# Performance work log

Hardware: AMD Instinct MI355X
Metric: run time of the kernel (lower is better)

Reference implementation:

```python
import math
import jax, jax.numpy as jnp
from jax import lax

D_MODEL = 1024
BATCH = 8
SEQ = 2048
DEPTH = 1
DEC_BATCH = 128
DEC_SEQ = 4

MIX_SSM = D_MODEL // 2
MIX_CONV = D_MODEL - MIX_SSM
SSM_GROUP_CH = 16
SSM_GROUPS = MIX_SSM // SSM_GROUP_CH
SSM_STATE = 64
CONV_K = 3
N_MEM = 256
XATTN_HEADS = 4
XATTN_HEAD_DIM = D_MODEL // XATTN_HEADS
D_FF = 256 * ((8 * D_MODEL // 3 + 255) // 256)
FFN_CONV_K = 3
EPS = 1e-6


F32 = jnp.float32


def rms_norm(x, g):
    xf = x.astype(F32)
    y = xf * lax.rsqrt(jnp.mean(xf * xf, axis=-1, keepdims=True) + EPS)
    return (y * g.astype(F32)).astype(x.dtype)


def causal_dwconv(x, w, prev):
    k = w.shape[0]
    t = x.shape[1]
    xp = jnp.concatenate([prev.astype(x.dtype), x], axis=1)
    y = xp[:, 0:t] * w[0]
    for j in range(1, k):
        y = y + xp[:, j:j + t] * w[j]
    return y, xp[:, t:]


def _complex_affine_combine(e1, e2):
    ar1, ai1, br1, bi1 = e1
    ar2, ai2, br2, bi2 = e2
    return (ar2 * ar1 - ai2 * ai1,
            ar2 * ai1 + ai2 * ar1,
            ar2 * br1 - ai2 * bi1 + br2,
            ar2 * bi1 + ai2 * br1 + bi2)


def s5_ssm(u, A_re, A_im, log_dt, B_re, B_im, C_re, C_im, D, s0):
    b, t, _ = u.shape
    G, P, N = SSM_GROUPS, SSM_GROUP_CH, SSM_STATE
    uf = u.astype(F32).reshape(b, t, G, P)
    dt = jnp.exp(log_dt.astype(F32))[:, None]
    lr = A_re.astype(F32)
    li = A_im.astype(F32)
    mag = jnp.exp(dt * lr)
    ph = dt * li
    ar = mag * jnp.cos(ph)
    ai = mag * jnp.sin(ph)
    den = lr * lr + li * li
    cr = ((ar - 1.0) * lr + ai * li) / den
    ci = (ai * lr - (ar - 1.0) * li) / den
    Br = B_re.astype(F32)
    Bi = B_im.astype(F32)
    bbr = cr[..., None] * Br - ci[..., None] * Bi
    bbi = cr[..., None] * Bi + ci[..., None] * Br
    bu_r = jnp.einsum('gnp,btgp->tbgn', bbr, uf)
    bu_i = jnp.einsum('gnp,btgp->tbgn', bbi, uf)
    a_r = jnp.broadcast_to(ar[None, None], (t, 1, G, N))
    a_i = jnp.broadcast_to(ai[None, None], (t, 1, G, N))
    acum_r, acum_i, s_r, s_i = lax.associative_scan(
        _complex_affine_combine, (a_r, a_i, bu_r, bu_i), axis=0)
    if s0 is not None:
        s0r = s0[0].astype(F32)[None]
        s0i = s0[1].astype(F32)[None]
        s_r, s_i = (s_r + acum_r * s0r - acum_i * s0i,
                    s_i + acum_r * s0i + acum_i * s0r)
    y = (jnp.einsum('gpn,tbgn->btgp', C_re.astype(F32), s_r)
         - jnp.einsum('gpn,tbgn->btgp', C_im.astype(F32), s_i)
         + D.astype(F32) * uf)
    return (y.reshape(b, t, MIX_SSM).astype(u.dtype),
            s_r[-1].astype(u.dtype), s_i[-1].astype(u.dtype))


def memory_kv(mem, g, w_k, w_v):
    b = mem.shape[0]
    m = rms_norm(mem, g)
    k = (m @ w_k).reshape(b, N_MEM, XATTN_HEADS, XATTN_HEAD_DIM)
    v = (m @ w_v).reshape(b, N_MEM, XATTN_HEADS, XATTN_HEAD_DIM)
    return k, v


def cross_attention(h, k, v, w_q, w_xo):
    b, t, _ = h.shape
    q = (h @ w_q).reshape(b, t, XATTN_HEADS, XATTN_HEAD_DIM)
    s = jnp.einsum('bthd,bmhd->bhtm', q, k.astype(q.dtype)).astype(F32) * (XATTN_HEAD_DIM ** -0.5)
    pr = jax.nn.softmax(s, axis=-1).astype(h.dtype)
    o = jnp.einsum('bhtm,bmhd->bthd', pr, v.astype(h.dtype)).reshape(b, t, XATTN_HEADS * XATTN_HEAD_DIM)
    return o @ w_xo


def decoder_layer(x, mem_k, mem_v, prev, p):
    b = x.shape[0]
    if prev is None:
        s0 = None
        conv_prev = jnp.zeros((b, CONV_K - 1, MIX_CONV), x.dtype)
        ffn_prev = jnp.zeros((b, FFN_CONV_K - 1, D_FF), x.dtype)
    else:
        s0 = (prev[0], prev[1])
        conv_prev, ffn_prev = prev[2], prev[3]

    h = rms_norm(x, p['norm_mix'])
    z = h @ p['w_in']
    u, xin, bg, cg = jnp.split(z, [MIX_SSM, MIX_SSM + MIX_CONV, MIX_SSM + 2 * MIX_CONV], axis=-1)
    y_ssm, s_re, s_im = s5_ssm(u, p['ssm_A_re'], p['ssm_A_im'], p['ssm_log_dt'], p['ssm_B_re'],
                               p['ssm_B_im'], p['ssm_C_re'], p['ssm_C_im'], p['ssm_D'], s0)
    y_ssm = jax.nn.gelu(y_ssm)
    y_ssm = y_ssm * jax.nn.sigmoid(y_ssm @ p['w_glu'] + p['b_glu'])
    conv_y, conv_buf = causal_dwconv(cg * xin, p['conv_w'], conv_prev)
    y_conv = bg * conv_y
    mixed = jnp.concatenate([rms_norm(y_ssm, p['norm_ssm_out']),
                             rms_norm(y_conv, p['norm_conv_out'])], axis=-1)
    x = x + mixed @ p['w_out']

    x = x + cross_attention(rms_norm(x, p['norm_xattn']), mem_k, mem_v, p['w_q'], p['w_xo'])

    h = rms_norm(x, p['norm_ffn'])
    a, ffn_buf = causal_dwconv(h @ p['w_up'], p['ffn_conv_w'], ffn_prev)
    x = x + (jax.nn.gelu(a) * (h @ p['w_gate'])) @ p['w_down']
    return x, (s_re, s_im, conv_buf, ffn_buf)


def setup_inputs(seed: int = 0) -> dict:
    key = jax.random.key(seed)
    ks = iter(jax.random.split(key, 48))
    L, D = DEPTH, D_MODEL
    G, N, P = SSM_GROUPS, SSM_STATE, SSM_GROUP_CH

    def nrm(shape, scale):
        return scale * jax.random.normal(next(ks), shape, F32)

    def gain(shape):
        return 1.0 + nrm(shape, 0.02)

    n_idx = jnp.arange(N, dtype=F32)
    return {
        "x_prompt": nrm((BATCH, SEQ, D), 1.0),
        "x_sample": nrm((DEC_BATCH, DEC_SEQ, D), 1.0),
        "mem_prompt": nrm((BATCH, N_MEM, D), 1.0),
        "cache_mem_k": nrm((L, DEC_BATCH, N_MEM, XATTN_HEADS, XATTN_HEAD_DIM), 1.0),
        "cache_mem_v": nrm((L, DEC_BATCH, N_MEM, XATTN_HEADS, XATTN_HEAD_DIM), 1.0),
        "state_ssm_re": nrm((L, DEC_BATCH, G, N), 0.1),
        "state_ssm_im": nrm((L, DEC_BATCH, G, N), 0.1),
        "state_conv": nrm((L, DEC_BATCH, CONV_K - 1, MIX_CONV), 1.0),
        "state_ffn_conv": nrm((L, DEC_BATCH, FFN_CONV_K - 1, D_FF), 1.0),
        "norm_mix": gain((L, D)),
        "w_in": nrm((L, D, MIX_SSM + 3 * MIX_CONV), D ** -0.5),
        "ssm_A_re": -0.5 + nrm((L, G, N), 0.01),
        "ssm_A_im": math.pi * n_idx + nrm((L, G, N), 0.01),
        "ssm_log_dt": jax.random.uniform(next(ks), (L, G), F32, math.log(1e-3), math.log(1e-1)),
        "ssm_B_re": nrm((L, G, N, P), (2 * P) ** -0.5),
        "ssm_B_im": nrm((L, G, N, P), (2 * P) ** -0.5),
        "ssm_C_re": nrm((L, G, P, N), (2 * N) ** -0.5),
        "ssm_C_im": nrm((L, G, P, N), (2 * N) ** -0.5),
        "ssm_D": nrm((L, G, P), 1.0),
        "w_glu": nrm((L, MIX_SSM, MIX_SSM), MIX_SSM ** -0.5),
        "b_glu": nrm((L, MIX_SSM), 0.02),
        "conv_w": nrm((L, CONV_K, MIX_CONV), CONV_K ** -0.5),
        "norm_ssm_out": gain((L, MIX_SSM)),
        "norm_conv_out": gain((L, MIX_CONV)),
        "w_out": nrm((L, D, D), D ** -0.5),
        "norm_xattn": gain((L, D)),
        "norm_mem": gain((L, D)),
        "w_q": nrm((L, D, XATTN_HEADS * XATTN_HEAD_DIM), D ** -0.5),
        "w_k": nrm((L, D, XATTN_HEADS * XATTN_HEAD_DIM), D ** -0.5),
        "w_v": nrm((L, D, XATTN_HEADS * XATTN_HEAD_DIM), D ** -0.5),
        "w_xo": nrm((L, XATTN_HEADS * XATTN_HEAD_DIM, D), D ** -0.5),
        "norm_ffn": gain((L, D)),
        "w_up": nrm((L, D, D_FF), D ** -0.5),
        "w_gate": nrm((L, D, D_FF), D ** -0.5),
        "ffn_conv_w": nrm((L, FFN_CONV_K, D_FF), FFN_CONV_K ** -0.5),
        "w_down": nrm((L, D_FF, D), D_FF ** -0.5),
        "norm_final": gain((D,)),
    }


def reference(x_prompt, x_sample, mem_prompt, cache_mem_k, cache_mem_v, state_ssm_re, state_ssm_im,
              state_conv, state_ffn_conv, norm_mix, w_in, ssm_A_re, ssm_A_im, ssm_log_dt, ssm_B_re,
              ssm_B_im, ssm_C_re, ssm_C_im, ssm_D, w_glu, b_glu, conv_w, norm_ssm_out, norm_conv_out,
              w_out, norm_xattn, norm_mem, w_q, w_k, w_v, w_xo, norm_ffn, w_up, w_gate, ffn_conv_w,
              w_down, norm_final):
    yp, ys = x_prompt, x_sample
    mk_p, mv_p, sre_p, sim_p, cb_p, fb_p = [], [], [], [], [], []
    sre_s, sim_s, cb_s, fb_s = [], [], [], []
    for l in range(DEPTH):
        p = dict(norm_mix=norm_mix[l], w_in=w_in[l], ssm_A_re=ssm_A_re[l], ssm_A_im=ssm_A_im[l],
                 ssm_log_dt=ssm_log_dt[l], ssm_B_re=ssm_B_re[l], ssm_B_im=ssm_B_im[l],
                 ssm_C_re=ssm_C_re[l], ssm_C_im=ssm_C_im[l], ssm_D=ssm_D[l], w_glu=w_glu[l],
                 b_glu=b_glu[l], conv_w=conv_w[l], norm_ssm_out=norm_ssm_out[l],
                 norm_conv_out=norm_conv_out[l], w_out=w_out[l], norm_xattn=norm_xattn[l],
                 w_q=w_q[l], w_xo=w_xo[l], norm_ffn=norm_ffn[l], w_up=w_up[l], w_gate=w_gate[l],
                 ffn_conv_w=ffn_conv_w[l], w_down=w_down[l])
        mk, mv = memory_kv(mem_prompt, norm_mem[l], w_k[l], w_v[l])
        yp, (a0, a1, a2, a3) = decoder_layer(yp, mk, mv, None, p)
        mk_p.append(mk); mv_p.append(mv)
        sre_p.append(a0); sim_p.append(a1); cb_p.append(a2); fb_p.append(a3)
        ys, (c0, c1, c2, c3) = decoder_layer(
            ys, cache_mem_k[l], cache_mem_v[l],
            (state_ssm_re[l], state_ssm_im[l], state_conv[l], state_ffn_conv[l]), p)
        sre_s.append(c0); sim_s.append(c1); cb_s.append(c2); fb_s.append(c3)
    yp = rms_norm(yp, norm_final)
    ys = rms_norm(ys, norm_final)
    return (yp, ys,
            jnp.stack(mk_p), jnp.stack(mv_p), jnp.stack(sre_p), jnp.stack(sim_p),
            jnp.stack(cb_p), jnp.stack(fb_p),
            jnp.stack(sre_s), jnp.stack(sim_s), jnp.stack(cb_s), jnp.stack(fb_s))
```

## Files before the change

kernel.hip:

```cpp
#include <hip/hip_runtime.h>
#include <hip/hip_cooperative_groups.h>
#include <cstdio>
#include <cstdint>
namespace cg = cooperative_groups;

#define LAS __attribute__((address_space(3)))
typedef unsigned short bf16_t;
typedef short bf16x8 __attribute__((ext_vector_type(8)));
typedef float f32x4 __attribute__((ext_vector_type(4)));
typedef float f32x2 __attribute__((ext_vector_type(2)));
typedef unsigned u32x4 __attribute__((ext_vector_type(4)));
typedef unsigned u32x2 __attribute__((ext_vector_type(2)));

constexpr int D = 1024, NP = 16384, NS = 512, MT = NP + NS;
constexpr int TP = 2048, TS = 4, BP = 8, BS = 128;
constexpr int NZ = 2048, MIX = 512, DFF = 2816, NUG = 2 * DFF;
constexpr int SG = 32, SP = 16, SN = 64, LCH = 64, NCH = TP / LCH;
constexpr int NMEM = 256, NH = 4, HD = 256;
constexpr float EPS = 1e-6f;
constexpr int NWAVES = 8, NTHREADS = 512;

constexpr size_t MiB = 1u << 20;
constexpr size_t WS_WIN = 0;
constexpr size_t WS_WKV = WS_WIN + 4 * MiB;
// ... 114 lines not shown
#pragma unroll
            for (int m = 0; m < 4; ++m)
#pragma unroll
                for (int n = 0; n < 2; ++n) acc[a][b][m][n] = (f32x4){0.f, 0.f, 0.f, 0.f};
    bf16x8 At[4][2], B0[2][2], B1[2][2];
    const char* cA = cur.A; const char* cB = cur.B;
    PG8_STAGE(PG8_SB(0, 0), cB, voffB); PG8_STAGE(PG8_SB(0, 1), cB + hstepB, voffB); PG8_STAGE(PG8_SA(0, 0), cA, voffA); PG8_STAGE(PG8_SA(0, 1), cA + hstepA, voffA);
    if (wr == 1) PG8_BAR;
    PG8_WAIT_V(2); PG8_BAR;
    PG8_STAGE(PG8_SB(1, 0), cB + kstep, voffB); PG8_STAGE(PG8_SA(1, 0), cA + kstep, voffA); PG8_STAGE(PG8_SB(1, 1), cB + hstepB + kstep, voffB);
    PG8_WAIT_V(6); PG8_BAR;
    for (;;) {
        const bool has_next = S.next(ui + 1, nxt);
        const char* nA = has_next ? nxt.A : cA; const char* nB = has_next ? nxt.B : cB;
        const int nt = cur.nt;
#pragma unroll 1
        for (int t = 0; t < nt; t += 2) {
            const bool last = (t == nt - 2);
            const char* a1 = cA + (size_t)(t + 1) * kstep;
            const char* a2 = last ? nA : cA + (size_t)(t + 2) * kstep; const char* b2 = last ? nB : cB + (size_t)(t + 2) * kstep;
            const char* a3 = a2 + kstep; const char* b3 = b2 + kstep;
            PG8_LDB(B0, 0, 0); PG8_LDB(B1, 0, 1); PG8_SCHED; PG8_LDA(At, 0, 0); PG8_STAGE(PG8_SA(1, 1), a1 + hstepA, voffA);
            PG8_WAIT_V(8); PG8_WAIT_L(0); PG8_BAR; PG8_MMA(0, 0, At, B0); PG8_MMA(0, 1, At, B1); PG8_BAR; PG8_SCHED;
            PG8_LDA(At, 0, 1); PG8_STAGE(PG8_SB(0, 0), b2, voffB); PG8_STAGE(PG8_SB(0, 1), b2 + hstepB, voffB); PG8_STAGE(PG8_SA(0, 0), a2, voffA);
            PG8_WAIT_V(8); PG8_WAIT_L(0); PG8_BAR; PG8_MMA(1, 0, At, B0); PG8_MMA(1, 1, At, B1); PG8_BAR; PG8_SCHED;
            PG8_LDB(B0, 1, 0); PG8_LDB(B1, 1, 1); PG8_SCHED; PG8_LDA(At, 1, 0); PG8_STAGE(PG8_SA(0, 1), a2 + hstepA, voffA);
            PG8_WAIT_V(8); PG8_WAIT_L(0); PG8_BAR; PG8_MMA(0, 0, At, B0); PG8_MMA(0, 1, At, B1); PG8_BAR; PG8_SCHED;
            PG8_LDA(At, 1, 1); PG8_STAGE(PG8_SB(1, 0), b3, voffB); PG8_STAGE(PG8_SB(1, 1), b3 + hstepB, voffB); PG8_STAGE(PG8_SA(1, 0), a3, voffA);
            PG8_WAIT_V(8); PG8_WAIT_L(0); PG8_BAR; PG8_MMA(1, 0, At, B0); PG8_MMA(1, 1, At, B1); PG8_BAR; PG8_SCHED;
        }
        if (wr == 0) PG8_BAR;
        E(acc, cur, wr, wc, fr, fq);
        if (!has_next) break;
#pragma unroll
        for (int a = 0; a < 2; ++a)
#pragma unroll
            for (int b = 0; b < 2; ++b)
#pragma unroll
                for (int m = 0; m < 4; ++m)
#pragma unroll
                    for (int n = 0; n < 2; ++n) acc[a][b][m][n] = (f32x4){0.f, 0.f, 0.f, 0.f};
        cur = nxt; cA = nA; cB = nB; ++ui;
        if (wr == 1) PG8_BAR;
    }
    PG8_WAIT_V(0);
// ... 20 lines not shown
        const int L = i * G + c, n0 = nM0 * nN0, n1 = nM1 * nN1 * ks1;
        if (L >= n0 + n1) return false;
        if (L < n0) { pg8::order_map(L, nM0, nN0, u.pm, u.pn); u.kind = 0; u.nt = nt0; u.ks = 0; u.A = A0 + (size_t)u.pm * a_pm; u.B = B0 + (size_t)u.pn * b_pn; }
        else { const int j = L - n0, ks = j % ks1, t = j / ks1; u.pm = pm1 + t % nM1; u.pn = t / nM1; u.kind = 1; u.nt = nt1; u.ks = ks;
               u.A = A1 + (size_t)u.pm * a_pm + (size_t)ks * nt1 * 128; u.B = B1 + (size_t)u.pn * b_pn + (size_t)ks * nt1 * 128; }
        return true;
    }
};

#define EPI_ROWS(...) _Pragma("unroll") for (int ai = 0; ai < 2; ++ai) _Pragma("unroll") for (int m = 0; m < 4; ++m) { const int row = u.pm * 256 + ai * 128 + wr * 64 + m * 16 + fr; \
    _Pragma("unroll") for (int bj = 0; bj < 2; ++bj) { const int col = u.pn * 256 + bj * 128 + wc * 32 + fq * 8; const f32x4 v0 = acc[ai][bj][m][0], v1 = acc[ai][bj][m][1]; __VA_ARGS__ } }

__device__ __forceinline__ u32x4 pack8(f32x4 v0, f32x4 v1) { u32x4 w; w.x = cvt_pk_bf16(v0[0], v0[1]); w.y = cvt_pk_bf16(v0[2], v0[3]); w.z = cvt_pk_bf16(v1[0], v1[1]); w.w = cvt_pk_bf16(v1[2], v1[3]); return w; }

struct EpiP1 {
    bf16_t* Z; float* outK; float* outV; bf16_t* KB; bf16_t* VT;
    __device__ __forceinline__ void operator()(Acc& acc, const Unit& u, int wr, int wc, int fr, int fq) const {
        if (u.kind == 0) {
            EPI_ROWS( *(u32x4*)(Z + (size_t)row * NZ + col) = pack8(v0, v1); )
        } else if (u.pn < 4) {
            EPI_ROWS( float* o = outK + (size_t)row * D + col; *(f32x4*)o = v0; *(f32x4*)(o + 4) = v1; *(u32x4*)(KB + (size_t)row * D + col) = pack8(v0, v1); )
        } else {
            EPI_ROWS( const int vc = col - 1024; float* o = outV + (size_t)row * D + vc; *(f32x4*)o = v0; *(f32x4*)(o + 4) = v1;
                      const int h = vc >> 8, d0 = vc & 255, key = row & 255; bf16_t* vt = VT + ((size_t)(u.pm * NH + h) * HD + d0) * NMEM + key;
                      const u32x4 w = pack8(v0, v1);
                      vt[0 * NMEM] = (bf16_t)(w.x & 0xffff); vt[1 * NMEM] = (bf16_t)(w.x >> 16); vt[2 * NMEM] = (bf16_t)(w.y & 0xffff); vt[3 * NMEM] = (bf16_t)(w.y >> 16);
                      vt[4 * NMEM] = (bf16_t)(w.z & 0xffff); vt[5 * NMEM] = (bf16_t)(w.z >> 16); vt[6 * NMEM] = (bf16_t)(w.w & 0xffff); vt[7 * NMEM] = (bf16_t)(w.w >> 16); )
        }
    }
};
struct EpiGlu {
    const bf16_t* YG; const float* bias; float* YS;
    __device__ __forceinline__ void operator()(Acc& acc, const Unit& u, int wr, int wc, int fr, int fq) const {
        EPI_ROWS( const u32x4 yw = *(const u32x4*)(YG + (size_t)row * MIX + col); const f32x4 b0 = *(const f32x4*)(bias + col), b1 = *(const f32x4*)(bias + col + 4);
                  f32x4 o0, o1;
                  o0[0] = bf_lo(yw.x) * sigmoidf(v0[0] + b0[0]); o0[1] = bf_hi(yw.x) * sigmoidf(v0[1] + b0[1]); o0[2] = bf_lo(yw.y) * sigmoidf(v0[2] + b0[2]); o0[3] = bf_hi(yw.y) * sigmoidf(v0[3] + b0[3]);
                  o1[0] = bf_lo(yw.z) * sigmoidf(v1[0] + b1[0]); o1[1] = bf_hi(yw.z) * sigmoidf(v1[1] + b1[1]); o1[2] = bf_lo(yw.w) * sigmoidf(v1[2] + b1[2]); o1[3] = bf_hi(yw.w) * sigmoidf(v1[3] + b1[3]);
                  float* o = YS + (size_t)row * MIX + col; *(f32x4*)o = o0; *(f32x4*)(o + 4) = o1; )
    }
};
struct EpiRes {
    const float* xp; float* X; float* PART; int first; bf16_t* Hn; const float* g; float* ssq;
    __device__ __forceinline__ void operator()(Acc& acc, const Unit& u, int wr, int wc, int fr, int fq) const {
        if (u.kind == 0) {
            f32x4 gv[2][2];
            if (Hn) {
#pragma unroll
                for (int bj = 0; bj < 2; ++bj) { const int col = u.pn * 256 + bj * 128 + wc * 32 + fq * 8; gv[bj][0] = *(const f32x4*)(g + col); gv[bj][1] = *(const f32x4*)(g + col + 4); }
            }
#pragma unroll
            for (int ai = 0; ai < 2; ++ai)
#pragma unroll
                for (int m = 0; m < 4; ++m) { const int row = u.pm * 256 + ai * 128 + wr * 64 + m * 16 + fr; float ss = 0.f;
#pragma unroll
                    for (int bj = 0; bj < 2; ++bj) { const int col = u.pn * 256 + bj * 128 + wc * 32 + fq * 8;
                        const float* b = first ? xp + (size_t)row * D : (const float*)(X + (size_t)row * D);
                        const f32x4 r0 = *(const f32x4*)(b + col) + acc[ai][bj][m][0], r1 = *(const f32x4*)(b + col + 4) + acc[ai][bj][m][1];
                        float* o = X + (size_t)row * D + col; *(f32x4*)o = r0; *(f32x4*)(o + 4) = r1;
                        if (Hn) { *(u32x4*)(Hn + (size_t)row * D + col) = pack8(r0 * gv[bj][0], r1 * gv[bj][1]);
                            ss += (r0[0] * r0[0] + r0[1] * r0[1]) + (r0[2] * r0[2] + r0[3] * r0[3]) + (r1[0] * r1[0] + r1[1] * r1[1]) + (r1[2] * r1[2] + r1[3] * r1[3]); } }
                    if (Hn) { ss += __shfl_xor(ss, 16); ss += __shfl_xor(ss, 32); if (fq == 0) unsafeAtomicAdd(ssq + row, ss); }
                    asm volatile("" ::: "memory"); }
        } else {
            EPI_ROWS( float* o = PART + ((size_t)u.ks * NS + (row - NP)) * D + col; *(f32x4*)o = v0; *(f32x4*)(o + 4) = v1; )
        }
    }
};
struct EpiQ {
    bf16_t* Q; float* PART; const float* ssq;
    __device__ __forceinline__ void operator()(Acc& acc, const Unit& u, int wr, int wc, int fr, int fq) const {
        if (u.kind == 0) {
#pragma unroll
            for (int ai = 0; ai < 2; ++ai)
#pragma unroll
                for (int m = 0; m < 4; ++m) { const int row = u.pm * 256 + ai * 128 + wr * 64 + m * 16 + fr; const float sc = 0.0625f / sqrtf(ssq[row] * (1.0f / D) + EPS);
#pragma unroll
                    for (int bj = 0; bj < 2; ++bj) { const int col = u.pn * 256 + bj * 128 + wc * 32 + fq * 8; *(u32x4*)(Q + (size_t)row * D + col) = pack8(acc[ai][bj][m][0] * sc, acc[ai][bj][m][1] * sc); } }
        } else {
            EPI_ROWS( float* o = PART + ((size_t)u.ks * NS + (row - NP)) * D + col; *(f32x4*)o = v0 * 0.0625f; *(f32x4*)(o + 4) = v1 * 0.0625f; )
        }
    }
};
struct EpiBf {
    bf16_t* O; int ld; float scale; const float* ssq;
    __device__ __forceinline__ void operator()(Acc& acc, const Unit& u, int wr, int wc, int fr, int fq) const {
#pragma unroll
        for (int ai = 0; ai < 2; ++ai)
#pragma unroll
            for (int m = 0; m < 4; ++m) { const int row = u.pm * 256 + ai * 128 + wr * 64 + m * 16 + fr;
                const float sc = (ssq && row < NP) ? scale / sqrtf(ssq[row] * (1.0f / D) + EPS) : scale;
#pragma unroll
                for (int bj = 0; bj < 2; ++bj) { const int col = u.pn * 256 + bj * 128 + wc * 32 + fq * 8; *(u32x4*)(O + (size_t)row * ld + col) = pack8(acc[ai][bj][m][0] * sc, acc[ai][bj][m][1] * sc); } }
    }
};
struct EpiSoftmax {
    bf16_t* PR; LAS unsigned char* lds;
    __device__ __forceinline__ void operator()(Acc& acc, const Unit& u, int wr, int wc, int fr, int fq) const {
        LAS f32x2* X = (LAS f32x2*)(lds + XCH_OFF);
#pragma unroll
        for (int ai = 0; ai < 2; ++ai)
#pragma unroll
            for (int m = 0; m < 4; ++m) {
                float mx = -3.0e38f;
#pragma unroll
                for (int bj = 0; bj < 2; ++bj)
#pragma unroll
                    for (int n = 0; n < 2; ++n) { const f32x4 x = acc[ai][bj][m][n]; mx = fmaxf(mx, fmaxf(fmaxf(x[0], x[1]), fmaxf(x[2], x[3]))); }
                mx = fmaxf(mx, __shfl_xor(mx, 16)); mx = fmaxf(mx, __shfl_xor(mx, 32));
                float s = 0.f;
#pragma unroll
// ... 18 lines not shown
                const float f = fast_exp(own - M) / tot;
                bf16_t* prow = PR + ((size_t)(u.pm * NH + u.pn) * 256 + rl) * 256;
#pragma unroll
                for (int bj = 0; bj < 2; ++bj) { const int col = bj * 128 + wc * 32 + fq * 8; *(u32x4*)(prow + col) = pack8(acc[ai][bj][m][0] * f, acc[ai][bj][m][1] * f); }
                asm volatile("" ::: "memory");
            }
    }
};


template <int CTRL> __device__ __forceinline__ float dppf(float v) { return __builtin_bit_cast(float, __builtin_amdgcn_update_dpp(0, __builtin_bit_cast(int, v), CTRL, 0xF, 0xF, true)); }
template <int CTRL> __device__ __forceinline__ float dppf_old(float old, float v) { return __builtin_bit_cast(float, __builtin_amdgcn_update_dpp(__builtin_bit_cast(int, old), __builtin_bit_cast(int, v), CTRL, 0xF, 0xF, false)); }
__device__ __forceinline__ float prev_row1(float cur, float pf) { float o = dppf<0x10F>(pf); asm volatile("" : "+v"(o)); float r = dppf_old<0x111>(o, cur); asm volatile("" : "+v"(r)); return r; }
__device__ __forceinline__ float prev_row2(float cur, float pf) { float o = dppf<0x10E>(pf); asm volatile("" : "+v"(o)); float r = dppf_old<0x112>(o, cur); asm volatile("" : "+v"(r)); return r; }
struct EpiFfn {
    bf16_t* ACT; const bf16_t* H; const bf16_t* WUG; const float* cw; const float* st_ffn; float* outFP; float* outFS; const float* ssq; LAS unsigned char* lds;
    __device__ __forceinline__ void operator()(Acc& acc, const Unit& u, int wr, int wc, int fr, int fq) const {
        const int lane = fq * 16 + fr, wid = wr * 4 + wc;
        LAS float* HB = (LAS float*)(lds + XCH_OFF);
        const bool sample = u.pm >= NP / 256;
        const int cl0 = wc * 32 + fq * 8, ch0 = u.pn * 128 + cl0;
        if (!sample) {
#pragma unroll
            for (int ai = 0; ai < 2; ++ai)
#pragma unroll
                for (int m = 0; m < 4; ++m) { const int row = u.pm * 256 + ai * 128 + wr * 64 + m * 16 + fr; const float rs = 1.0f / sqrtf(ssq[row] * (1.0f / D) + EPS);
#pragma unroll
                    for (int bj = 0; bj < 2; ++bj) { acc[ai][bj][m][0] *= rs; acc[ai][bj][m][1] *= rs; } }
            if ((u.pm & 7) != 0) {
                f32x4 hacc = (f32x4){0.f, 0.f, 0.f, 0.f};
// ... 339 lines not shown
}

__device__ __forceinline__ const float* ld_in(int k) {
    const __attribute__((address_space(4))) unsigned long long* t = (const __attribute__((address_space(4))) unsigned long long*)__builtin_amdgcn_kernarg_segment_ptr();
    asm volatile("" : "+s"(t));
    return (const float*)t[k];
}
__global__ void __launch_bounds__(NTHREADS, 2) hymba_fwd(Args args) {
    extern __shared__ __attribute__((aligned(16))) unsigned char lds_raw[];
    LAS unsigned char* lds = (LAS unsigned char*)lds_raw;
    cg::grid_group grid = cg::this_grid();
    const int tid = threadIdx.x, lane = tid & 63, wave = __builtin_amdgcn_readfirstlane(tid >> 6);
    const int G = gridDim.x, bx = blockIdx.x;
    const int gw = bx * NWAVES + wave, NGW = G * NWAVES;
#define IN(k) ld_in(k)
    unsigned char* ws = (unsigned char*)ld_in(38); float* out = (float*)ld_in(37);
    unsigned* barw = (unsigned*)(ws + WS_CTL);
    volatile LAS unsigned* bst = (volatile LAS unsigned*)(lds + XCH_OFF + 8192);
    if (bx == 0) for (int i = tid; i < XCD_BAR_WORDS; i += NTHREADS) barw[i] = 0u;
    if (tid < 2) bst[tid] = 0u;
    bf16_t* WIN = (bf16_t*)(ws + WS_WIN); bf16_t* WKV = (bf16_t*)(ws + WS_WKV); bf16_t* WGLU = (bf16_t*)(ws + WS_WGLU); bf16_t* WOUT = (bf16_t*)(ws + WS_WOUT);
    bf16_t* WQ = (bf16_t*)(ws + WS_WQ); bf16_t* WXO = (bf16_t*)(ws + WS_WXO); bf16_t* WUG = (bf16_t*)(ws + WS_WUG); bf16_t* WDN = (bf16_t*)(ws + WS_WDN);
    bf16_t* H = (bf16_t*)(ws + WS_H); float* X = (float*)(ws + WS_X);
    bf16_t* Z = (bf16_t*)(ws + WS_Z); bf16_t* YG = (bf16_t*)(ws + WS_YG); float* YS = (float*)(ws + WS_YS); bf16_t* MIXN = (bf16_t*)(ws + WS_MIXN);
    bf16_t* Q = (bf16_t*)(ws + WS_Q); bf16_t* PR = (bf16_t*)(ws + WS_PR); bf16_t* O = (bf16_t*)(ws + WS_O);
    bf16_t* MN = (bf16_t*)(ws + WS_MN); bf16_t* KB = (bf16_t*)(ws + WS_KB); bf16_t* VT = (bf16_t*)(ws + WS_VT);
    float* SE = (float*)(ws + WS_SE); float* SI = (float*)(ws + WS_SI); float* BB = (float*)(ws + WS_BB); float* AT = (float*)(ws + WS_AT);
    float* PART = (float*)(ws + WS_PART); float* SSQ = (float*)(ws + WS_SSQ);
    bf16_t* BTR = (bf16_t*)(ws + WS_BTR); bf16_t* BTI = (bf16_t*)(ws + WS_BTI); bf16_t* CT = (bf16_t*)(ws + WS_CT);
    bf16_t* UG = (bf16_t*)(ws + WS_UG); bf16_t* ACT = (bf16_t*)(ws + WS_ACT);

    if (PH(0)) {
        const float* x_prompt = IN(0); const float* x_sample = IN(1); const float* mem_prompt = IN(2); const float* norm_mix = IN(9); const float* w_in = IN(10);
        const float* C_re = IN(16); const float* C_im = IN(17);
        const float* A_re = IN(11); const float* A_im = IN(12); const float* log_dt = IN(13); const float* B_re = IN(14); const float* B_im = IN(15);
        const float* w_glu = IN(19); const float* w_out = IN(24); const float* norm_mem = IN(26); const float* w_q = IN(27); const float* w_k = IN(28); const float* w_v = IN(29); const float* w_xo = IN(30);
        const float* w_up = IN(32); const float* w_gate = IN(33); const float* w_down = IN(35);
        constexpr int J_IN = 32 * 8, J_D = 32 * 4, J_GLU = 16 * 2, J_UP = 32 * 11, J_DN = 88 * 4;
        constexpr int NITEMS = J_IN + 5 * J_D + J_GLU + 2 * J_UP + J_DN;
        for (int it = gw; it < NITEMS; it += NGW) {
            int r = it;
            if (r < J_UP) { transpose_item2(w_up, D, DFF, WUG, 0, r, lane, 1); continue; } r -= J_UP;
            if (r < J_UP) { transpose_item2(w_gate, D, DFF, WUG, 0, r, lane, 2); continue; } r -= J_UP;
            if (r < J_DN) { transpose_item2(w_down, DFF, D, WDN, 0, r, lane, 0); continue; } r -= J_DN;
            if (r < J_IN) { transpose_item2(w_in, D, NZ, WIN, 0, r, lane, 0); continue; } r -= J_IN;
            if (r < J_D) { transpose_item2(w_k, D, D, WKV, 0, r, lane, 0); continue; } r -= J_D;
            if (r < J_D) { transpose_item2(w_v, D, D, WKV, D, r, lane, 0); continue; } r -= J_D;
            if (r < J_D) { transpose_item2(w_out, D, D, WOUT, 0, r, lane, 0); continue; } r -= J_D;
            if (r < J_D) { transpose_item2(w_q, D, D, WQ, 0, r, lane, 0); continue; } r -= J_D;
            if (r < J_D) { transpose_item2(w_xo, D, D, WXO, 0, r, lane, 0); continue; } r -= J_D;
            transpose_item2(w_glu, MIX, MIX, WGLU, 0, r, lane, 0);
        }
        for (int m = 2 * gw; m < MT; m += 2 * NGW) {
            const float* xa = m < NP ? x_prompt + (size_t)m * D : x_sample + (size_t)(m - NP) * D;
            rms_row2_bf16(xa, xa + D, norm_mix, H + (size_t)m * D, H + (size_t)(m + 1) * D, lane);
        }
        for (int m = 2 * gw; m < BP * NMEM; m += 2 * NGW) rms_row2_bf16(mem_prompt + (size_t)m * D, mem_prompt + (size_t)(m + 1) * D, norm_mem, MN + (size_t)m * D, MN + (size_t)(m + 1) * D, lane);
        for (size_t i = (size_t)bx * NTHREADS + tid; i < (size_t)NS * D / 4; i += (size_t)G * NTHREADS) { ((f32x4*)(X + (size_t)NP * D))[i] = ((const f32x4*)x_sample)[i]; }
        for (int i = bx * NTHREADS + tid; i < 2 * NP; i += G * NTHREADS) SSQ[i] = 0.f;
        const int gt = bx * NTHREADS + tid;
        if (gt < SG * SN) {
            const int g = gt / SN;
            const float dt = expf(log_dt[g]), lr = A_re[gt], li = A_im[gt];
            const float mag = expf(dt * lr), ph = dt * li;
            double th = (double)ph * (1.0 / 1024.0), t2 = th * th;
            double c = 1.0 - t2 * (0.5 - t2 * (1.0 / 24.0 - t2 * (1.0 / 720.0)));
            double s = th * (1.0 - t2 * (1.0 / 6.0 - t2 * (1.0 / 120.0 - t2 * (1.0 / 5040.0))));
#pragma unroll 1
            for (int k = 0; k < 10; ++k) { const double c2 = c * c - s * s, s2 = 2.0 * c * s; c = c2; s = s2; }
            const float ar = mag * (float)c, ai = mag * (float)s;
            const float den = lr * lr + li * li;
            const float cr = ((ar - 1.0f) * lr + ai * li) / den, ci = (ai * lr - (ar - 1.0f) * li) / den;
#pragma unroll
            for (int p = 0; p < 16; ++p) { const float br = B_re[(size_t)gt * SP + p], bi = B_im[(size_t)gt * SP + p];
// ... 97 lines not shown
            { const float* e = SE + ((size_t)(b * SG + g) * NCH) * 128;
              for (int cc = 0; cc < c; ++cc) { const float er = e[cc * 128 + lane], ei = e[cc * 128 + 64 + lane]; const float nr = aLr * sr - aLi * si + er, ni = aLr * si + aLi * sr + ei; sr = nr; si = ni; } }
#ifdef OLD_PASS2
            ssm_tile<true>(Z + (size_t)(b * TP + c * LCH) * NZ + g * SP, LCH, sr, si, BB, AT, C_re, C_im, Dssm, g, YG + (size_t)(b * TP + c * LCH) * MIX, lane);
#else
            ssm_chunk<true>(lds + wave * 16384, Z + (size_t)(b * TP + c * LCH) * NZ + g * SP, sr, si, T, YG + (size_t)(b * TP + c * LCH) * MIX + g * SP, lane);
            if (c == NCH - 1) { out[O_SRP + (size_t)(b * SG + g) * SN + lane] = sr; out[O_SIP + (size_t)(b * SG + g) * SN + lane] = si; }
#endif
        }
    }
    GSYNC();

    if (PH(5)) {
        const float* b_glu = IN(20);
        Sched2 S{G, bx, MT / 256, MIX / 256, 8, 0, 0, 4, 1, 0, (const char*)YG, (const char*)WGLU, nullptr, nullptr, (size_t)256 * MIX * 2, (size_t)256 * MIX * 2};
        EpiGlu E{YG, b_glu, YS};
        pg8::gemm_phase(lds, MIX, MIX, S, E);
    }
    GSYNC();

    if (PH(6)) {
        const float* norm_ssm = IN(22);
        for (int r = gw; r < MT; r += NGW) {
            const f32x4* yr = (const f32x4*)(YS + (size_t)r * MIX) + lane; const f32x4 a = yr[0], b = yr[64];
            const float ss = (a[0] * a[0] + a[1] * a[1]) + (a[2] * a[2] + a[3] * a[3]) + (b[0] * b[0] + b[1] * b[1]) + (b[2] * b[2] + b[3] * b[3]);
            const float rstd = 1.0f / sqrtf(wave_sum(ss) * (1.0f / MIX) + EPS);
            const f32x4 ga = ((const f32x4*)norm_ssm)[lane], gb = ((const f32x4*)norm_ssm)[lane + 64];
            u32x2 w0, w1; w0.x = cvt_pk_bf16(a[0] * rstd * ga[0], a[1] * rstd * ga[1]); w0.y = cvt_pk_bf16(a[2] * rstd * ga[2], a[3] * rstd * ga[3]);
            w1.x = cvt_pk_bf16(b[0] * rstd * gb[0], b[1] * rstd * gb[1]); w1.y = cvt_pk_bf16(b[2] * rstd * gb[2], b[3] * rstd * gb[3]);
            u32x2* o8 = (u32x2*)(MIXN + (size_t)r * D) + lane; o8[0] = w0; o8[64] = w1;
        }
    }
    GSYNC();

    if (PH(7)) {
        const float* x_prompt = IN(0);
        Sched2 S{G, bx, NP / 256, D / 256, 16, NS / 256, D / 256, 4, 4, NP / 256, (const char*)MIXN, (const char*)WOUT, (const char*)MIXN, (const char*)WOUT, (size_t)256 * D * 2, (size_t)256 * D * 2};
        EpiRes E{x_prompt, X, PART, 1, H, IN(25), SSQ};
        pg8::gemm_phase(lds, D, D, S, E);
    }
    GSYNC();

    if (PH(8)) for (int m = NP + gw; m < MT; m += NGW) { add_parts(X + (size_t)m * D, PART + (size_t)(m - NP) * D, 4, (size_t)NS * D, lane); rms_row_bf16(X + (size_t)m * D, IN(25), H + (size_t)m * D, lane); }
    GSYNC();

    if (PH(9)) {
        Sched2 S{G, bx, NP / 256, D / 256, 16, NS / 256, D / 256, 4, 4, NP / 256, (const char*)H, (const char*)WQ, (const char*)H, (const char*)WQ, (size_t)256 * D * 2, (size_t)256 * D * 2};
        EpiQ E{Q, PART, SSQ};
        pg8::gemm_phase(lds, D, D, S, E);
    }
    GSYNC();

    if (PH(10)) {
        const float* cache_k = IN(3); const float* cache_v = IN(4);
        struct SchedQK { int G, c; const char* Q; const char* KB;
            __device__ __forceinline__ bool next(int i, Unit& u) const { const int L = i * G + c; if (L >= 64 * NH) return false; pg8::order_map(L, 64, NH, u.pm, u.pn); u.kind = 0; u.nt = 4; u.ks = 0;
                u.A = Q + ((size_t)u.pm * 256 * D + (size_t)u.pn * HD) * 2; u.B = KB + ((size_t)(u.pm >> 3) * NMEM * D + (size_t)u.pn * HD) * 2; return true; } };
        SchedQK S{G, bx, (const char*)Q, (const char*)KB};
        EpiSoftmax E{PR, lds};
#ifndef NO_QK
        pg8::gemm_phase(lds, D, D, S, E);
#endif

        {
        struct SchedPV { int G, c; const char* PR; const char* VT;
            __device__ __forceinline__ bool next(int i, Unit& u) const { const int L = i * G + c; if (L >= 64 * NH) return false; pg8::order_map(L, 64, NH, u.pm, u.pn); u.kind = 0; u.nt = 4; u.ks = 0;
                u.A = PR + (size_t)(u.pm * NH + u.pn) * 256 * 256 * 2; u.B = VT + (size_t)((u.pm >> 3) * NH + u.pn) * HD * NMEM * 2; return true; } };
        SchedPV S{G, bx, (const char*)PR, (const char*)VT};
        EpiBf E{O, D, 1.0f, nullptr};
        pg8::gemm_phase(lds, NMEM, NMEM, S, E);
        }
#ifndef NO_SATT
        LAS float* sc = (LAS float*)lds;
        LAS float* pr = (LAS float*)(lds + 4096);
        LAS float* po = (LAS float*)(lds + 8192);
        for (int unit = bx; unit < BS * NH; unit += G) {
            const int b = unit / NH, h = unit % NH;
            float q[4][4];
#pragma unroll
            for (int qi = 0; qi < 4; ++qi) { const float* qp = PART + (size_t)(b * TS + qi) * D + h * HD + 4 * lane; const f32x4 w = (*(const f32x4*)qp + *(const f32x4*)(qp + (size_t)NS * D)) + (*(const f32x4*)(qp + (size_t)2 * NS * D) + *(const f32x4*)(qp + (size_t)3 * NS * D)); q[qi][0] = w[0]; q[qi][1] = w[1]; q[qi][2] = w[2]; q[qi][3] = w[3]; }
            const float* kbase = cache_k + ((size_t)(b * NMEM) * NH + h) * HD + 4 * lane;
            const float* vbase = cache_v + ((size_t)(b * NMEM) * NH + h) * HD + 4 * lane;
// ... 37 lines not shown
            }
            __syncthreads();
            {
                const int idx = tid * 2, qi = idx >> 8, d = idx & 255; float a0 = 0.f, a1 = 0.f;
#pragma unroll
                for (int w = 0; w < 8; ++w) { const f32x2 t2 = *(LAS f32x2*)(po + (w * 4 + qi) * 256 + d); a0 += t2[0]; a1 += t2[1]; }
                *(unsigned*)(O + (size_t)(NP + b * TS + qi) * D + h * HD + d) = cvt_pk_bf16(a0, a1);
            }
        }
#endif
    }
    GSYNC();

    if (PH(12)) {
        Sched2 S{G, bx, NP / 256, D / 256, 16, NS / 256, D / 256, 4, 4, NP / 256, (const char*)O, (const char*)WXO, (const char*)O, (const char*)WXO, (size_t)256 * D * 2, (size_t)256 * D * 2};
        EpiRes E{nullptr, X, PART, 0, H, IN(31), SSQ + NP};
        pg8::gemm_phase(lds, D, D, S, E);
    }
    GSYNC();

    if (PH(13)) for (int m = NP + gw; m < MT; m += NGW) { add_parts(X + (size_t)m * D, PART + (size_t)(m - NP) * D, 4, (size_t)NS * D, lane); rms_row_bf16(X + (size_t)m * D, IN(31), H + (size_t)m * D, lane); }
    GSYNC();

    if (PH(14)) {
        Sched2 S{G, bx, MT / 256, NUG / 256, 16, 0, 0, 4, 1, 0, (const char*)H, (const char*)WUG, nullptr, nullptr, (size_t)256 * D * 2, (size_t)256 * D * 2};
        EpiFfn E{ACT, H, WUG, IN(34), IN(8), out + O_FP, out + O_FS, SSQ + NP, lds};
        pg8::gemm_phase(lds, D, D, S, E);
    }
    GSYNC();

    if (PH(16)) {
        Sched2 S{G, bx, NP / 256, D / 256, DFF / 64, NS / 256, D / 256, 4, DFF / 256, NP / 256, (const char*)ACT, (const char*)WDN, (const char*)ACT, (const char*)WDN, (size_t)256 * DFF * 2, (size_t)256 * DFF * 2};
        EpiRes E{nullptr, X, PART, 0, nullptr, nullptr, nullptr};
        pg8::gemm_phase(lds, DFF, DFF, S, E);
    }
    GSYNC();

    if (PH(17)) for (int m = gw; m < MT; m += NGW) { if (m >= NP) add_parts(X + (size_t)m * D, PART + (size_t)(m - NP) * D, DFF / 256, (size_t)NS * D, lane); rms_row_f32(X + (size_t)m * D, IN(36), out + (size_t)m * D, lane); }
}

extern "C" void kernel_launch(void* const* d_in, const int* in_sizes, int n_in, void* d_out, int out_size, void* d_ws, size_t ws_size, hipStream_t stream) {
    static int grid = 0;
    if (grid == 0) {
        if (n_in != 37 || (size_t)out_size != O_END || ws_size < WS_END) { fprintf(stderr, "kernel_launch: unexpected sizes n_in %d out %d ws %zu\n", n_in, out_size, ws_size); grid = -1; return; }
        int dev = 0, cus = 0, per_cu = 0;
        (void)hipGetDevice(&dev); (void)hipDeviceGetAttribute(&cus, hipDeviceAttributeMultiprocessorCount, dev);
        (void)hipFuncSetAttribute((const void*)hymba_fwd, hipFuncAttributeMaxDynamicSharedMemorySize, LDS_BYTES);
        (void)hipOccupancyMaxActiveBlocksPerMultiprocessor(&per_cu, (const void*)hymba_fwd, NTHREADS, LDS_BYTES);
        if (per_cu < 1) { fprintf(stderr, "kernel_launch: occupancy query reports %d blocks per CU\n", per_cu); per_cu = 1; }
        (void)hipGetLastError();
        grid = cus;
        if (grid % 8) grid -= grid % 8;
    }
    if (grid < 0) return;
    Args a{};
// ... 7 lines not shown
```

Baseline: 1.081 ms.

## Fuse SSM-branch RMSNorm into GLU epilogue and out-projection mid-K rescale

Removes the separate phase 6 pass (and its grid sync) that RMS-normalized the S5 group output. The GLU GEMM epilogue now writes gamma-scaled bf16 values directly into MIXN and atomically accumulates per-row sum of squares. The out-projection GEMM then applies the per-row rstd to its accumulator after the first 8 K-steps, which cover the SSM half; sample split-K partials are scaled the same way. The intent is to save a global pass and a barrier, at the cost of atomics and rescaling inside the GEMM loop. Pointer variables also become macros, likely to reduce register pressure.

```diff
diff --git a/kernel.hip b/kernel.hip
--- a/kernel.hip
+++ b/kernel.hip
@@ -152,8 +152,13 @@
         const bool has_next = S.next(ui + 1, nxt);
         const char* nA = has_next ? nxt.A : cA; const char* nB = has_next ? nxt.B : cB;
         const int nt = cur.nt;
+        int t = 0;
 #pragma unroll 1
-        for (int t = 0; t < nt; t += 2) {
+        for (int pass = 0; pass < (Epi::HAS_MID ? 2 : 1); ++pass) {
+        const bool do_mid = Epi::HAS_MID && pass == 0 && cur.kind == 0;
+        const int te = do_mid ? 8 : nt;
+#pragma unroll 1
+        for (; t < te; t += 2) {
             const bool last = (t == nt - 2);
             const char* a1 = cA + (size_t)(t + 1) * kstep;
             const char* a2 = last ? nA : cA + (size_t)(t + 2) * kstep; const char* b2 = last ? nB : cB + (size_t)(t + 2) * kstep;
@@ -167,6 +172,8 @@
             PG8_LDA(At, 1, 1); PG8_STAGE(PG8_SB(1, 0), b3, voffB); PG8_STAGE(PG8_SB(1, 1), b3 + hstepB, voffB); PG8_STAGE(PG8_SA(1, 0), a3, voffA);
             PG8_WAIT_V(8); PG8_WAIT_L(0); PG8_BAR; PG8_MMA(1, 0, At, B0); PG8_MMA(1, 1, At, B1); PG8_BAR; PG8_SCHED;
         }
+        if constexpr (Epi::HAS_MID) { if (do_mid) E.mid(acc, cur, wr, fr); }
+        }
         if (wr == 0) PG8_BAR;
         E(acc, cur, wr, wc, fr, fq);
         if (!has_next) break;
@@ -217,6 +224,7 @@
 __device__ __forceinline__ u32x4 pack8(f32x4 v0, f32x4 v1) { u32x4 w; w.x = cvt_pk_bf16(v0[0], v0[1]); w.y = cvt_pk_bf16(v0[2], v0[3]); w.z = cvt_pk_bf16(v1[0], v1[1]); w.w = cvt_pk_bf16(v1[2], v1[3]); return w; }
 
 struct EpiP1 {
+    static constexpr bool HAS_MID = false;
     bf16_t* Z; float* outK; float* outV; bf16_t* KB; bf16_t* VT;
     __device__ __forceinline__ void operator()(Acc& acc, const Unit& u, int wr, int wc, int fr, int fq) const {
         if (u.kind == 0) {
@@ -233,24 +241,42 @@
     }
 };
 struct EpiGlu {
-    const bf16_t* YG; const float* bias; float* YS;
+    static constexpr bool HAS_MID = false;
+    const bf16_t* YG; const float* bias; const float* g; bf16_t* MIXN; float* ssq;
     __device__ __forceinline__ void operator()(Acc& acc, const Unit& u, int wr, int wc, int fr, int fq) const {
-        EPI_ROWS( const u32x4 yw = *(const u32x4*)(YG + (size_t)row * MIX + col); const f32x4 b0 = *(const f32x4*)(bias + col), b1 = *(const f32x4*)(bias + col + 4);
-                  f32x4 o0, o1;
-                  o0[0] = bf_lo(yw.x) * sigmoidf(v0[0] + b0[0]); o0[1] = bf_hi(yw.x) * sigmoidf(v0[1] + b0[1]); o0[2] = bf_lo(yw.y) * sigmoidf(v0[2] + b0[2]); o0[3] = bf_hi(yw.y) * sigmoidf(v0[3] + b0[3]);
-                  o1[0] = bf_lo(yw.z) * sigmoidf(v1[0] + b1[0]); o1[1] = bf_hi(yw.z) * sigmoidf(v1[1] + b1[1]); o1[2] = bf_lo(yw.w) * sigmoidf(v1[2] + b1[2]); o1[3] = bf_hi(yw.w) * sigmoidf(v1[3] + b1[3]);
-                  float* o = YS + (size_t)row * MIX + col; *(f32x4*)o = o0; *(f32x4*)(o + 4) = o1; )
+        f32x4 bv[2][2], gv[2][2];
+#pragma unroll
+        for (int bj = 0; bj < 2; ++bj) { const int col = u.pn * 256 + bj * 128 + wc * 32 + fq * 8; bv[bj][0] = *(const f32x4*)(bias + col); bv[bj][1] = *(const f32x4*)(bias + col + 4); gv[bj][0] = *(const f32x4*)(g + col); gv[bj][1] = *(const f32x4*)(g + col + 4); }
+#pragma unroll
+        for (int ai = 0; ai < 2; ++ai)
+#pragma unroll
+            for (int m = 0; m < 4; ++m) { const int row = u.pm * 256 + ai * 128 + wr * 64 + m * 16 + fr; float ss = 0.f;
+#pragma unroll
+                for (int bj = 0; bj < 2; ++bj) { const int col = u.pn * 256 + bj * 128 + wc * 32 + fq * 8;
+                    const u32x4 yw = *(const u32x4*)(YG + (size_t)row * MIX + col); const f32x4 v0 = acc[ai][bj][m][0] + bv[bj][0], v1 = acc[ai][bj][m][1] + bv[bj][1];
+                    f32x4 o0, o1;
+                    o0[0] = bf_lo(yw.x) * sigmoidf(v0[0]); o0[1] = bf_hi(yw.x) * sigmoidf(v0[1]); o0[2] = bf_lo(yw.y) * sigmoidf(v0[2]); o0[3] = bf_hi(yw.y) * sigmoidf(v0[3]);
+                    o1[0] = bf_lo(yw.z) * sigmoidf(v1[0]); o1[1] = bf_hi(yw.z) * sigmoidf(v1[1]); o1[2] = bf_lo(yw.w) * sigmoidf(v1[2]); o1[3] = bf_hi(yw.w) * sigmoidf(v1[3]);
+                    ss += (o0[0] * o0[0] + o0[1] * o0[1]) + (o0[2] * o0[2] + o0[3] * o0[3]) + (o1[0] * o1[0] + o1[1] * o1[1]) + (o1[2] * o1[2] + o1[3] * o1[3]);
+                    *(u32x4*)(MIXN + (size_t)row * D + col) = pack8(o0 * gv[bj][0], o1 * gv[bj][1]); }
+                ss += __shfl_xor(ss, 16); ss += __shfl_xor(ss, 32); if (fq == 0) unsafeAtomicAdd(ssq + row, ss);
+                asm volatile("" ::: "memory"); }
     }
 };
-struct EpiRes {
-    const float* xp; float* X; float* PART; int first; bf16_t* Hn; const float* g; float* ssq;
+template <bool MID> struct EpiRes {
+    static constexpr bool HAS_MID = MID;
+    const float* xp; float* X; float* PART; int first; bf16_t* Hn; const float* g; float* ssq; const float* ssqg;
+    __device__ __forceinline__ void mid(Acc& acc, const Unit& u, int wr, int fr) const {
+#pragma unroll
+        for (int ai = 0; ai < 2; ++ai)
+#pragma unroll
+            for (int m = 0; m < 4; ++m) { const int row = u.pm * 256 + ai * 128 + wr * 64 + m * 16 + fr; const float rs = 1.0f / sqrtf(ssqg[row] * (1.0f / MIX) + EPS);
+#pragma unroll
+                for (int bj = 0; bj < 2; ++bj) { acc[ai][bj][m][0] *= rs; acc[ai][bj][m][1] *= rs; }
+                asm volatile("" ::: "memory"); }
+    }
     __device__ __forceinline__ void operator()(Acc& acc, const Unit& u, int wr, int wc, int fr, int fq) const {
         if (u.kind == 0) {
-            f32x4 gv[2][2];
-            if (Hn) {
-#pragma unroll
-                for (int bj = 0; bj < 2; ++bj) { const int col = u.pn * 256 + bj * 128 + wc * 32 + fq * 8; gv[bj][0] = *(const f32x4*)(g + col); gv[bj][1] = *(const f32x4*)(g + col + 4); }
-            }
 #pragma unroll
             for (int ai = 0; ai < 2; ++ai)
 #pragma unroll
@@ -260,16 +286,24 @@
                         const float* b = first ? xp + (size_t)row * D : (const float*)(X + (size_t)row * D);
                         const f32x4 r0 = *(const f32x4*)(b + col) + acc[ai][bj][m][0], r1 = *(const f32x4*)(b + col + 4) + acc[ai][bj][m][1];
                         float* o = X + (size_t)row * D + col; *(f32x4*)o = r0; *(f32x4*)(o + 4) = r1;
-                        if (Hn) { *(u32x4*)(Hn + (size_t)row * D + col) = pack8(r0 * gv[bj][0], r1 * gv[bj][1]);
+                        if (Hn) { const f32x4 g0 = *(const f32x4*)(g + col), g1 = *(const f32x4*)(g + col + 4); *(u32x4*)(Hn + (size_t)row * D + col) = pack8(r0 * g0, r1 * g1);
                             ss += (r0[0] * r0[0] + r0[1] * r0[1]) + (r0[2] * r0[2] + r0[3] * r0[3]) + (r1[0] * r1[0] + r1[1] * r1[1]) + (r1[2] * r1[2] + r1[3] * r1[3]); } }
                     if (Hn) { ss += __shfl_xor(ss, 16); ss += __shfl_xor(ss, 32); if (fq == 0) unsafeAtomicAdd(ssq + row, ss); }
                     asm volatile("" ::: "memory"); }
         } else {
-            EPI_ROWS( float* o = PART + ((size_t)u.ks * NS + (row - NP)) * D + col; *(f32x4*)o = v0; *(f32x4*)(o + 4) = v1; )
+#pragma unroll
+            for (int ai = 0; ai < 2; ++ai)
+#pragma unroll
+                for (int m = 0; m < 4; ++m) { const int row = u.pm * 256 + ai * 128 + wr * 64 + m * 16 + fr;
+                    float rs = 1.0f; if (MID) { if (u.ks < 2) rs = 1.0f / sqrtf(ssqg[row] * (1.0f / MIX) + EPS); }
+#pragma unroll
+                    for (int bj = 0; bj < 2; ++bj) { const int col = u.pn * 256 + bj * 128 + wc * 32 + fq * 8;
+                        float* o = PART + ((size_t)u.ks * NS + (row - NP)) * D + col; *(f32x4*)o = acc[ai][bj][m][0] * rs; *(f32x4*)(o + 4) = acc[ai][bj][m][1] * rs; } }
         }
     }
 };
 struct EpiQ {
+    static constexpr bool HAS_MID = false;
     bf16_t* Q; float* PART; const float* ssq;
     __device__ __forceinline__ void operator()(Acc& acc, const Unit& u, int wr, int wc, int fr, int fq) const {
         if (u.kind == 0) {
@@ -285,6 +319,7 @@
     }
 };
 struct EpiBf {
+    static constexpr bool HAS_MID = false;
     bf16_t* O; int ld; float scale; const float* ssq;
     __device__ __forceinline__ void operator()(Acc& acc, const Unit& u, int wr, int wc, int fr, int fq) const {
 #pragma unroll
@@ -297,6 +332,7 @@
     }
 };
 struct EpiSoftmax {
+    static constexpr bool HAS_MID = false;
     bf16_t* PR; LAS unsigned char* lds;
     __device__ __forceinline__ void operator()(Acc& acc, const Unit& u, int wr, int wc, int fr, int fq) const {
         LAS f32x2* X = (LAS f32x2*)(lds + XCH_OFF);
@@ -345,6 +381,7 @@
 __device__ __forceinline__ float prev_row1(float cur, float pf) { float o = dppf<0x10F>(pf); asm volatile("" : "+v"(o)); float r = dppf_old<0x111>(o, cur); asm volatile("" : "+v"(r)); return r; }
 __device__ __forceinline__ float prev_row2(float cur, float pf) { float o = dppf<0x10E>(pf); asm volatile("" : "+v"(o)); float r = dppf_old<0x112>(o, cur); asm volatile("" : "+v"(r)); return r; }
 struct EpiFfn {
+    static constexpr bool HAS_MID = false;
     bf16_t* ACT; const bf16_t* H; const bf16_t* WUG; const float* cw; const float* st_ffn; float* outFP; float* outFS; const float* ssq; LAS unsigned char* lds;
     __device__ __forceinline__ void operator()(Acc& acc, const Unit& u, int wr, int wc, int fr, int fq) const {
         const int lane = fq * 16 + fr, wid = wr * 4 + wc;
@@ -714,21 +751,43 @@
     const int G = gridDim.x, bx = blockIdx.x;
     const int gw = bx * NWAVES + wave, NGW = G * NWAVES;
 #define IN(k) ld_in(k)
-    unsigned char* ws = (unsigned char*)ld_in(38); float* out = (float*)ld_in(37);
-    unsigned* barw = (unsigned*)(ws + WS_CTL);
+#define ws ((unsigned char*)ld_in(38))
+#define out ((float*)ld_in(37))
+#define barw ((unsigned*)(ws + WS_CTL))
+#define WIN ((bf16_t*)(ws + WS_WIN))
+#define WKV ((bf16_t*)(ws + WS_WKV))
+#define WGLU ((bf16_t*)(ws + WS_WGLU))
+#define WOUT ((bf16_t*)(ws + WS_WOUT))
+#define WQ ((bf16_t*)(ws + WS_WQ))
+#define WXO ((bf16_t*)(ws + WS_WXO))
+#define WUG ((bf16_t*)(ws + WS_WUG))
+#define WDN ((bf16_t*)(ws + WS_WDN))
+#define H ((bf16_t*)(ws + WS_H))
+#define X ((float*)(ws + WS_X))
+#define Z ((bf16_t*)(ws + WS_Z))
+#define YG ((bf16_t*)(ws + WS_YG))
+#define YS ((float*)(ws + WS_YS))
+#define MIXN ((bf16_t*)(ws + WS_MIXN))
+#define Q ((bf16_t*)(ws + WS_Q))
+#define PR ((bf16_t*)(ws + WS_PR))
+#define O ((bf16_t*)(ws + WS_O))
+#define MN ((bf16_t*)(ws + WS_MN))
+#define KB ((bf16_t*)(ws + WS_KB))
+#define VT ((bf16_t*)(ws + WS_VT))
+#define SE ((float*)(ws + WS_SE))
+#define SI ((float*)(ws + WS_SI))
+#define BB ((float*)(ws + WS_BB))
+#define AT ((float*)(ws + WS_AT))
+#define PART ((float*)(ws + WS_PART))
+#define SSQ ((float*)(ws + WS_SSQ))
+#define BTR ((bf16_t*)(ws + WS_BTR))
+#define BTI ((bf16_t*)(ws + WS_BTI))
+#define CT ((bf16_t*)(ws + WS_CT))
+#define UG ((bf16_t*)(ws + WS_UG))
+#define ACT ((bf16_t*)(ws + WS_ACT))
     volatile LAS unsigned* bst = (volatile LAS unsigned*)(lds + XCH_OFF + 8192);
     if (bx == 0) for (int i = tid; i < XCD_BAR_WORDS; i += NTHREADS) barw[i] = 0u;
     if (tid < 2) bst[tid] = 0u;
-    bf16_t* WIN = (bf16_t*)(ws + WS_WIN); bf16_t* WKV = (bf16_t*)(ws + WS_WKV); bf16_t* WGLU = (bf16_t*)(ws + WS_WGLU); bf16_t* WOUT = (bf16_t*)(ws + WS_WOUT);
-    bf16_t* WQ = (bf16_t*)(ws + WS_WQ); bf16_t* WXO = (bf16_t*)(ws + WS_WXO); bf16_t* WUG = (bf16_t*)(ws + WS_WUG); bf16_t* WDN = (bf16_t*)(ws + WS_WDN);
-    bf16_t* H = (bf16_t*)(ws + WS_H); float* X = (float*)(ws + WS_X);
-    bf16_t* Z = (bf16_t*)(ws + WS_Z); bf16_t* YG = (bf16_t*)(ws + WS_YG); float* YS = (float*)(ws + WS_YS); bf16_t* MIXN = (bf16_t*)(ws + WS_MIXN);
-    bf16_t* Q = (bf16_t*)(ws + WS_Q); bf16_t* PR = (bf16_t*)(ws + WS_PR); bf16_t* O = (bf16_t*)(ws + WS_O);
-    bf16_t* MN = (bf16_t*)(ws + WS_MN); bf16_t* KB = (bf16_t*)(ws + WS_KB); bf16_t* VT = (bf16_t*)(ws + WS_VT);
-    float* SE = (float*)(ws + WS_SE); float* SI = (float*)(ws + WS_SI); float* BB = (float*)(ws + WS_BB); float* AT = (float*)(ws + WS_AT);
-    float* PART = (float*)(ws + WS_PART); float* SSQ = (float*)(ws + WS_SSQ);
-    bf16_t* BTR = (bf16_t*)(ws + WS_BTR); bf16_t* BTI = (bf16_t*)(ws + WS_BTI); bf16_t* CT = (bf16_t*)(ws + WS_CT);
-    bf16_t* UG = (bf16_t*)(ws + WS_UG); bf16_t* ACT = (bf16_t*)(ws + WS_ACT);
 
     if (PH(0)) {
         const float* x_prompt = IN(0); const float* x_sample = IN(1); const float* mem_prompt = IN(2); const float* norm_mix = IN(9); const float* w_in = IN(10);
@@ -756,8 +815,8 @@
             rms_row2_bf16(xa, xa + D, norm_mix, H + (size_t)m * D, H + (size_t)(m + 1) * D, lane);
         }
         for (int m = 2 * gw; m < BP * NMEM; m += 2 * NGW) rms_row2_bf16(mem_prompt + (size_t)m * D, mem_prompt + (size_t)(m + 1) * D, norm_mem, MN + (size_t)m * D, MN + (size_t)(m + 1) * D, lane);
-        for (size_t i = (size_t)bx * NTHREADS + tid; i < (size_t)NS * D / 4; i += (size_t)G * NTHREADS) { ((f32x4*)(X + (size_t)NP * D))[i] = ((const f32x4*)x_sample)[i]; }
-        for (int i = bx * NTHREADS + tid; i < 2 * NP; i += G * NTHREADS) SSQ[i] = 0.f;
+        for (int i = bx * NTHREADS + tid; i < NS * D / 4; i += G * NTHREADS) { ((f32x4*)(X + (size_t)NP * D))[i] = ((const f32x4*)x_sample)[i]; }
+        for (int i = bx * NTHREADS + tid; i < 2 * NP + MT; i += G * NTHREADS) SSQ[i] = 0.f;
         const int gt = bx * NTHREADS + tid;
         if (gt < SG * SN) {
             const int g = gt / SN;
@@ -885,29 +944,15 @@
     if (PH(5)) {
         const float* b_glu = IN(20);
         Sched2 S{G, bx, MT / 256, MIX / 256, 8, 0, 0, 4, 1, 0, (const char*)YG, (const char*)WGLU, nullptr, nullptr, (size_t)256 * MIX * 2, (size_t)256 * MIX * 2};
-        EpiGlu E{YG, b_glu, YS};
+        EpiGlu E{YG, b_glu, IN(22), MIXN, SSQ + 2 * NP};
         pg8::gemm_phase(lds, MIX, MIX, S, E);
-    }
-    GSYNC();
-
-    if (PH(6)) {
-        const float* norm_ssm = IN(22);
-        for (int r = gw; r < MT; r += NGW) {
-            const f32x4* yr = (const f32x4*)(YS + (size_t)r * MIX) + lane; const f32x4 a = yr[0], b = yr[64];
-            const float ss = (a[0] * a[0] + a[1] * a[1]) + (a[2] * a[2] + a[3] * a[3]) + (b[0] * b[0] + b[1] * b[1]) + (b[2] * b[2] + b[3] * b[3]);
-            const float rstd = 1.0f / sqrtf(wave_sum(ss) * (1.0f / MIX) + EPS);
-            const f32x4 ga = ((const f32x4*)norm_ssm)[lane], gb = ((const f32x4*)norm_ssm)[lane + 64];
-            u32x2 w0, w1; w0.x = cvt_pk_bf16(a[0] * rstd * ga[0], a[1] * rstd * ga[1]); w0.y = cvt_pk_bf16(a[2] * rstd * ga[2], a[3] * rstd * ga[3]);
-            w1.x = cvt_pk_bf16(b[0] * rstd * gb[0], b[1] * rstd * gb[1]); w1.y = cvt_pk_bf16(b[2] * rstd * gb[2], b[3] * rstd * gb[3]);
-            u32x2* o8 = (u32x2*)(MIXN + (size_t)r * D) + lane; o8[0] = w0; o8[64] = w1;
-        }
     }
     GSYNC();
 
     if (PH(7)) {
         const float* x_prompt = IN(0);
         Sched2 S{G, bx, NP / 256, D / 256, 16, NS / 256, D / 256, 4, 4, NP / 256, (const char*)MIXN, (const char*)WOUT, (const char*)MIXN, (const char*)WOUT, (size_t)256 * D * 2, (size_t)256 * D * 2};
-        EpiRes E{x_prompt, X, PART, 1, H, IN(25), SSQ};
+        EpiRes<true> E{x_prompt, X, PART, 1, H, IN(25), SSQ, SSQ + 2 * NP};
         pg8::gemm_phase(lds, D, D, S, E);
     }
     GSYNC();
@@ -924,9 +969,9 @@
 
     if (PH(10)) {
         const float* cache_k = IN(3); const float* cache_v = IN(4);
-        struct SchedQK { int G, c; const char* Q; const char* KB;
+        struct SchedQK { int G, c; const char* q_; const char* kb_;
             __device__ __forceinline__ bool next(int i, Unit& u) const { const int L = i * G + c; if (L >= 64 * NH) return false; pg8::order_map(L, 64, NH, u.pm, u.pn); u.kind = 0; u.nt = 4; u.ks = 0;
-                u.A = Q + ((size_t)u.pm * 256 * D + (size_t)u.pn * HD) * 2; u.B = KB + ((size_t)(u.pm >> 3) * NMEM * D + (size_t)u.pn * HD) * 2; return true; } };
+                u.A = q_ + ((size_t)u.pm * 256 * D + (size_t)u.pn * HD) * 2; u.B = kb_ + ((size_t)(u.pm >> 3) * NMEM * D + (size_t)u.pn * HD) * 2; return true; } };
         SchedQK S{G, bx, (const char*)Q, (const char*)KB};
         EpiSoftmax E{PR, lds};
 #ifndef NO_QK
@@ -934,9 +979,9 @@
 #endif
 
         {
-        struct SchedPV { int G, c; const char* PR; const char* VT;
+        struct SchedPV { int G, c; const char* pr_; const char* vt_;
             __device__ __forceinline__ bool next(int i, Unit& u) const { const int L = i * G + c; if (L >= 64 * NH) return false; pg8::order_map(L, 64, NH, u.pm, u.pn); u.kind = 0; u.nt = 4; u.ks = 0;
-                u.A = PR + (size_t)(u.pm * NH + u.pn) * 256 * 256 * 2; u.B = VT + (size_t)((u.pm >> 3) * NH + u.pn) * HD * NMEM * 2; return true; } };
+                u.A = pr_ + (size_t)(u.pm * NH + u.pn) * 256 * 256 * 2; u.B = vt_ + (size_t)((u.pm >> 3) * NH + u.pn) * HD * NMEM * 2; return true; } };
         SchedPV S{G, bx, (const char*)PR, (const char*)VT};
         EpiBf E{O, D, 1.0f, nullptr};
         pg8::gemm_phase(lds, NMEM, NMEM, S, E);
@@ -1004,7 +1049,7 @@
 
     if (PH(12)) {
         Sched2 S{G, bx, NP / 256, D / 256, 16, NS / 256, D / 256, 4, 4, NP / 256, (const char*)O, (const char*)WXO, (const char*)O, (const char*)WXO, (size_t)256 * D * 2, (size_t)256 * D * 2};
-        EpiRes E{nullptr, X, PART, 0, H, IN(31), SSQ + NP};
+        EpiRes<false> E{nullptr, X, PART, 0, H, IN(31), SSQ + NP, nullptr};
         pg8::gemm_phase(lds, D, D, S, E);
     }
     GSYNC();
@@ -1021,7 +1066,7 @@
 
     if (PH(16)) {
         Sched2 S{G, bx, NP / 256, D / 256, DFF / 64, NS / 256, D / 256, 4, DFF / 256, NP / 256, (const char*)ACT, (const char*)WDN, (const char*)ACT, (const char*)WDN, (size_t)256 * DFF * 2, (size_t)256 * DFF * 2};
-        EpiRes E{nullptr, X, PART, 0, nullptr, nullptr, nullptr};
+        EpiRes<false> E{nullptr, X, PART, 0, nullptr, nullptr, nullptr, nullptr};
         pg8::gemm_phase(lds, DFF, DFF, S, E);
     }
     GSYNC();
@@ -1029,6 +1074,41 @@
     if (PH(17)) for (int m = gw; m < MT; m += NGW) { if (m >= NP) add_parts(X + (size_t)m * D, PART + (size_t)(m - NP) * D, DFF / 256, (size_t)NS * D, lane); rms_row_f32(X + (size_t)m * D, IN(36), out + (size_t)m * D, lane); }
 }
 
+#undef barw
+#undef WIN
+#undef WKV
+#undef WGLU
+#undef WOUT
+#undef WQ
+#undef WXO
+#undef WUG
+#undef WDN
+#undef H
+#undef X
+#undef Z
+#undef YG
+#undef YS
+#undef MIXN
+#undef Q
+#undef PR
+#undef O
+#undef MN
+#undef KB
+#undef VT
+#undef SE
+#undef SI
+#undef BB
+#undef AT
+#undef PART
+#undef SSQ
+#undef BTR
+#undef BTI
+#undef CT
+#undef UG
+#undef ACT
+#undef ws
+#undef out
+#undef IN
 extern "C" void kernel_launch(void* const* d_in, const int* in_sizes, int n_in, void* d_out, int out_size, void* d_ws, size_t ws_size, hipStream_t stream) {
     static int grid = 0;
     if (grid == 0) {
```

Measured after the change: 1.063 ms. About the same (-1.6%).
